# Performance work log

Measured on AMD Instinct MI355X. Metric: run time of the kernel, lower is better.

The kernel has to match this reference:

```python
"""One layer of a hybrid decoder trunk with parallel head groups (Hymba-style), followed by the final RMSNorm.

Inputs:
  x   (BATCH, SEQ, D_MODEL) float32  residual stream
  mem (BATCH, MEM_LEN, D_MODEL) float32  fixed memory tokens
  plus learned parameters (see setup_inputs).
Output: (BATCH, SEQ, D_MODEL).

Per layer:
  1. x += W_out( concat[ norm(dilated-window attention heads), norm(short gated conv channels) ] ),
     with both head groups cut from ONE combined input projection of rmsnorm(x).
  2. x += 4-head cross-attention from rmsnorm(x) into rmsnorm(mem).
  3. x += squared-ReLU MLP(rmsnorm(x)).
Then a final RMSNorm.
"""
import math
import jax, jax.numpy as jnp
from jax import lax

D_MODEL = 1024
BATCH = 8
SEQ = 4096
DEPTH = 1

MEM_LEN = 256
ATT_WIDTH = D_MODEL // 2
HEAD_DIM = 64
N_ATT_HEADS = ATT_WIDTH // HEAD_DIM
CONV_WIDTH = D_MODEL - ATT_WIDTH
CONV_K = 3
DILATED_PATTERNS = ((128, 1), (512, 4), (2048, 16))
N_MEM_HEADS = 4
MEM_HEAD_DIM = D_MODEL // N_MEM_HEADS
D_FF = 4 * D_MODEL
NORM_EPS = 1e-6
NEG_INF = -1e30
IN_COLS = 3 * ATT_WIDTH + 3 * CONV_WIDTH


def rms_norm(x, g):
    xf = x.astype(jnp.float32)
    y = xf * lax.rsqrt(jnp.mean(xf * xf, axis=-1, keepdims=True) + NORM_EPS)
    return (y * g.astype(jnp.float32)).astype(x.dtype)


def dilated_window_attention(q, k, v, window, dilation):
    """Causal dilated sliding-window attention, NoPE.
    q, k, v: (B, S, H, E). Query t attends to keys t - j*dilation, j = 0..window//dilation.
    Keys are gathered by stride: positions are regrouped by residue mod dilation, giving
    subsequences on which the pattern is a plain causal band of window//dilation steps,
    evaluated as banded blocks (current block + previous block).
    Returns output (B, S, H, E) and log softmax denominator (B, S, H) in float32."""
    b, s, h, e = q.shape
    steps = window // dilation
    span = steps * dilation
    s_pad = -(-s // span) * span
    nb = s_pad // span
    pad = ((0, 0), (0, s_pad - s), (0, 0), (0, 0))

    def blocks(t):
        return jnp.pad(t, pad).reshape(b, nb, steps, dilation, h, e)

    def with_prev(t):
        prev = jnp.pad(t, ((0, 0), (1, 0), (0, 0), (0, 0), (0, 0), (0, 0)))[:, :-1]
        return jnp.concatenate([prev, t], axis=2)

    qb = blocks(q)
    kk = with_prev(blocks(k))
    vv = with_prev(blocks(v))
    scale = 1.0 / math.sqrt(e)
    scores = jnp.einsum('bnqrhe,bnkrhe->bnrhqk', qb, kk).astype(jnp.float32) * scale
    i = jnp.arange(steps)[:, None]
    j = jnp.arange(2 * steps)[None, :]
    band = (j >= i) & (j <= i + steps)
    has_prev = (jnp.arange(nb) > 0)[:, None, None]
    valid = band[None] & (has_prev | (j[None] >= steps))
    scores = jnp.where(valid[None, :, None, None], scores, NEG_INF)
    lse = jax.nn.logsumexp(scores, axis=-1)
    p = jnp.exp(scores - lse[..., None]).astype(v.dtype)
    o = jnp.einsum('bnrhqk,bnkrhe->bnqrhe', p, vv)
    o = o.reshape(b, s_pad, h, e)[:, :s]
    lse = jnp.transpose(lse, (0, 1, 4, 2, 3)).reshape(b, s_pad, h)[:, :s]
    return o, lse


def short_gated_conv(bg, cg, xc, conv_w):
    """y = B * causal_depthwise_conv3(C * x); inputs (B, S, CONV_WIDTH), conv_w (CONV_K, CONV_WIDTH)."""
    u = cg * xc
    up = jnp.pad(u, ((0, 0), (CONV_K - 1, 0), (0, 0)))
    s = u.shape[1]
    conv = sum(up[:, tap:tap + s] * conv_w[tap] for tap in range(CONV_K))
    return bg * conv


def hybrid_mixer(h, w_in, conv_w, g_attn_out, g_conv_out, w_out):
    b, s, _ = h.shape
    proj = h @ w_in
    q, k, v, bg, cg, xc = jnp.split(proj, 6, axis=-1)
    q = q.reshape(b, s, N_ATT_HEADS, HEAD_DIM)
    k = k.reshape(b, s, N_ATT_HEADS, HEAD_DIM)
    v = v.reshape(b, s, N_ATT_HEADS, HEAD_DIM)
    outs, lses = [], []
    for window, dilation in DILATED_PATTERNS:
        o, lse = dilated_window_attention(q, k, v, window, dilation)
        outs.append(o)
        lses.append(lse)
    mix_w = jax.nn.softmax(jnp.stack(lses, axis=0), axis=0)
    attn = jnp.einsum('pbsh,pbshe->bshe', mix_w, jnp.stack(outs, axis=0).astype(jnp.float32))
    attn = attn.astype(h.dtype).reshape(b, s, ATT_WIDTH)
    conv = short_gated_conv(bg, cg, xc, conv_w)
    merged = jnp.concatenate([rms_norm(attn, g_attn_out), rms_norm(conv, g_conv_out)], axis=-1)
    return merged @ w_out


def memory_cross_attention(h, mem_n, w_q_mem, w_kv_mem, w_o_mem):
    b, s, _ = h.shape
    q = (h @ w_q_mem).reshape(b, s, N_MEM_HEADS, MEM_HEAD_DIM)
    kv = mem_n @ w_kv_mem
    k, v = jnp.split(kv, 2, axis=-1)
    k = k.reshape(b, MEM_LEN, N_MEM_HEADS, MEM_HEAD_DIM)
    v = v.reshape(b, MEM_LEN, N_MEM_HEADS, MEM_HEAD_DIM)
    scores = jnp.einsum('bshe,bmhe->bhsm', q, k).astype(jnp.float32) / math.sqrt(MEM_HEAD_DIM)
    p = jax.nn.softmax(scores, axis=-1).astype(v.dtype)
    o = jnp.einsum('bhsm,bmhe->bshe', p, v).reshape(b, s, D_MODEL)
    return o @ w_o_mem


def squared_relu_mlp(h, w_up, w_down):
    a = jax.nn.relu(h @ w_up)
    return (a * a) @ w_down


def setup_inputs(seed: int = 0) -> dict:
    key = jax.random.key(seed)
    ks = jax.random.split(key, 17)
    f32 = jnp.float32

    def dense(k, fan_in, shape, gain=1.0):
        return jax.random.normal(k, shape, f32) * (gain * fan_in ** -0.5)

    def gain(k, n):
        return 1.0 + 0.02 * jax.random.normal(k, (n,), f32)

    return {
        "x": jax.random.normal(ks[0], (BATCH, SEQ, D_MODEL), f32),
        "mem": jax.random.normal(ks[1], (BATCH, MEM_LEN, D_MODEL), f32),
        "g_mix": gain(ks[2], D_MODEL),
        "w_in": dense(ks[3], D_MODEL, (D_MODEL, IN_COLS)),
        "conv_w": dense(ks[4], CONV_K, (CONV_K, CONV_WIDTH)),
        "g_attn_out": gain(ks[5], ATT_WIDTH),
        "g_conv_out": gain(ks[6], CONV_WIDTH),
        "w_out": dense(ks[7], D_MODEL, (D_MODEL, D_MODEL), 0.5),
        "g_xattn": gain(ks[8], D_MODEL),
        "g_mem": gain(ks[9], D_MODEL),
        "w_q_mem": dense(ks[10], D_MODEL, (D_MODEL, D_MODEL)),
        "w_kv_mem": dense(ks[11], D_MODEL, (D_MODEL, 2 * D_MODEL)),
        "w_o_mem": dense(ks[12], D_MODEL, (D_MODEL, D_MODEL), 0.5),
        "g_mlp": gain(ks[13], D_MODEL),
        "w_up": dense(ks[14], D_MODEL, (D_MODEL, D_FF)),
        "w_down": dense(ks[15], D_FF, (D_FF, D_MODEL), 0.5),
        "g_final": gain(ks[16], D_MODEL),
    }


def reference(x, mem, g_mix, w_in, conv_w, g_attn_out, g_conv_out, w_out,
              g_xattn, g_mem, w_q_mem, w_kv_mem, w_o_mem,
              g_mlp, w_up, w_down, g_final):
    for _ in range(DEPTH):
        x = x + hybrid_mixer(rms_norm(x, g_mix), w_in, conv_w, g_attn_out, g_conv_out, w_out)
        x = x + memory_cross_attention(rms_norm(x, g_xattn), rms_norm(mem, g_mem),
                                       w_q_mem, w_kv_mem, w_o_mem)
        x = x + squared_relu_mlp(rms_norm(x, g_mlp), w_up, w_down)
    return rms_norm(x, g_final)
```

## Files before the change

kernel.hip:

```cpp
#include <hip/hip_runtime.h>
#include <hip/hip_cooperative_groups.h>
#include <cstdio>
#include <cstdint>
namespace cg = cooperative_groups;

#ifndef N_LAUNCHES
#define N_LAUNCHES 1
#endif
#ifndef NAIVE_ATTN
#define NAIVE_ATTN 0
#endif

namespace pg8 {
#define PG8_LAS __attribute__((address_space(3)))
typedef unsigned short bf16_t;
typedef short bf16x8 __attribute__((ext_vector_type(8)));
typedef float f32x4 __attribute__((ext_vector_type(4)));
typedef unsigned u32x4 __attribute__((ext_vector_type(4)));
constexpr int BM = 256, BK = 64, HALF = 128, HTB = HALF * BK * 2  , STAGE_BYTES = 8 * HTB, NXCD = 8, WGM = 8;

__host__ __device__ __forceinline__ int lds_byte(int r, int c) { const int st = (r >> 4) * 2 + (c >> 5), rr = r & 15, cc = c & 31, ob = rr * 64 + cc * 2; return st * 1024 + (ob ^ (((ob >> 9) & 1) << 5)); }
__host__ __device__ __forceinline__ void stage_rc(int b, int& R, int& C) { const int st = b / 1024, sb = b % 1024, swz = sb ^ (((sb >> 9) & 1) << 5); R = (st >> 1) * 16 + swz / 64; C = (st & 1) * 32 + (swz % 64) / 2; }
__host__ __device__ __forceinline__ int perm32(int rho) { const int n = rho >> 4, i = rho & 15; return 8 * (i >> 2) + 4 * n + (i & 3); }

// ... 19 lines not shown
__device__ __forceinline__ void row_scales(const float* SS, int row0, int fq, float (&rs)[2][4]) {
    f32x4 t[2][4];
#pragma unroll
    for (int ai = 0; ai < 2; ++ai)
#pragma unroll
        for (int m = 0; m < 4; ++m) t[ai][m] = *(const f32x4*)(SS + (size_t)(row0 + ai * HALF + m * 16) * 16 + fq * 4);
#pragma unroll
    for (int ai = 0; ai < 2; ++ai)
#pragma unroll
        for (int m = 0; m < 4; ++m) { float s = (t[ai][m][0] + t[ai][m][1]) + (t[ai][m][2] + t[ai][m][3]); s += __shfl_xor(s, 16); s += __shfl_xor(s, 32); rs[ai][m] = __builtin_amdgcn_rsqf(s * (1.0f / 1024.0f) + 1e-6f); }
}
struct EpiStore {
    static constexpr bool PERM = true, AFTER_DRAIN = false;
    bf16_t* O; int ldc; int npn_scaled; float scale0;
    __device__ __forceinline__ void operator()(f32x4 (&acc)[2][2][4][2], const Unit& u, int wr, int wc, int fr, int fq) const {
        const int row0 = u.pm * BM + wr * 64 + fr, col0 = u.pn * BM + wc * 32 + 8 * fq;
        const float sc = (u.pn < npn_scaled) ? scale0 : 1.0f;
#pragma unroll
        for (int ai = 0; ai < 2; ++ai)
#pragma unroll
            for (int m = 0; m < 4; ++m) { bf16_t* rowp = O + (size_t)(row0 + ai * HALF + m * 16) * ldc + col0;
#pragma unroll
                for (int bj = 0; bj < 2; ++bj) *(u32x4*)(rowp + bj * HALF) = pack8(acc[ai][bj][m][0] * sc, acc[ai][bj][m][1] * sc); }
    }
};
template <bool BASE_BF16> struct EpiResid {
    static constexpr bool PERM = true, AFTER_DRAIN = false;
    const void* base; float* out; bf16_t* xb; float* SS;
    __device__ __forceinline__ void operator()(f32x4 (&acc)[2][2][4][2], const Unit& u, int wr, int wc, int fr, int fq) const {
        const int row0 = u.pm * BM + wr * 64 + fr, col0 = u.pn * BM + wc * 32 + 8 * fq;
#pragma unroll
        for (int ai = 0; ai < 2; ++ai) {
            u32x4 wb[4][2]; f32x4 fb[4][2][2];
#pragma unroll
            for (int m = 0; m < 4; ++m)
#pragma unroll
                for (int bj = 0; bj < 2; ++bj) { const size_t off = (size_t)(row0 + ai * HALF + m * 16) * 1024 + col0 + bj * HALF;
                    if (BASE_BF16) wb[m][bj] = *(const u32x4*)((const bf16_t*)base + off);
                    else { fb[m][bj][0] = *(const f32x4*)((const float*)base + off); fb[m][bj][1] = *(const f32x4*)((const float*)base + off + 4); } }
#pragma unroll
            for (int m = 0; m < 4; ++m) { const int row = row0 + ai * HALF + m * 16; float ss = 0.f;
#pragma unroll
                for (int bj = 0; bj < 2; ++bj) { const size_t off = (size_t)row * 1024 + col0 + bj * HALF;
                    f32x4 b0, b1;
                    if (BASE_BF16) { const u32x4 w = wb[m][bj];
                        b0 = (f32x4){__uint_as_float(w.x << 16), __uint_as_float(w.x & 0xffff0000u), __uint_as_float(w.y << 16), __uint_as_float(w.y & 0xffff0000u)};
// ... 253 lines not shown
struct SchedMt {
    int G, c; const char* KV; const char* WqS;
    __device__ __forceinline__ bool next(int i, pg8::Unit& u) const { const int L = i * G + c; if (L >= 128) return false; const int b = L >> 4, h = (L >> 2) & 3, pn = L & 3;
        u.pm = b * 4 + h; u.pn = pn; u.a = KV + ((size_t)(b * 256) * 2048 + h * 256) * 2; u.b = WqS + ((size_t)pn * 256 * 1024 + h * 256) * 2; return true; }
    __device__ __forceinline__ void a_ready(const pg8::Unit&) const {}
    __device__ __forceinline__ void done(const pg8::Unit&) const {}
};
struct SchedNt {
    int G, c; const char* KV; const char* WoT;
    __device__ __forceinline__ bool next(int i, pg8::Unit& u) const { const int L = i * G + ((c + G / 2) % G); if (L >= 128) return false; const int b = L >> 4, pmc = (L >> 2) & 3, h = L & 3;
        u.pm = b * 4 + pmc; u.pn = h; u.a = WoT + ((size_t)pmc * 256 * 1024 + h * 256) * 2; u.b = KV + ((size_t)(b * 256) * 2048 + 1024 + h * 256) * 2; return true; }
    __device__ __forceinline__ void a_ready(const pg8::Unit&) const {}
    __device__ __forceinline__ void done(const pg8::Unit&) const {}
};

constexpr int NB = 8, SEQ = 4096, DM = 1024, MTOK = NB * SEQ, MEMLEN = 256, MMEM = NB * MEMLEN, INC = 3072, FF = 4096, AW = 512;
constexpr float EPS = 1e-6f, LOG2E = 1.4426950408889634f;
constexpr int NWAVES = 8;
constexpr size_t MiB = 1u << 20;
constexpr size_t WS_WIN = 1 * MiB, WS_WOUT = 7 * MiB, WS_WQS = 9 * MiB, WS_WKV = 11 * MiB, WS_WO = 15 * MiB, WS_WUP = 17 * MiB, WS_WDN = 25 * MiB;
constexpr size_t WS_MEMN = 33 * MiB, WS_KV = 37 * MiB, WS_MT = 45 * MiB, WS_NT = 61 * MiB, WS_SS1 = 77 * MiB, WS_SS2 = 79 * MiB;
constexpr size_t WS_H1 = 96 * MiB;
constexpr size_t WS_PROJ = 160 * MiB;
constexpr int HIDP = 4096 + 64;
constexpr size_t WS_MRG = 358 * MiB;
constexpr size_t WS_HID = 96 * MiB;
constexpr size_t WS_LSE = 82 * MiB;
constexpr size_t WS_OP01 = 96 * MiB;
constexpr size_t WS_OP2 = 422 * MiB;
constexpr size_t WS_END = 454 * MiB;
static_assert(WS_HID + (size_t)MTOK * HIDP * 2 <= WS_MRG && WS_MRG + (size_t)MTOK * 1024 * 2 <= WS_OP2 && WS_OP2 + (size_t)MTOK * AW * 2 <= WS_END, "d_ws map");
constexpr int RING_BYTES = 131072, XCH_OFF = RING_BYTES, LDS_BYTES = RING_BYTES + 8192 + 4096;

#define LAS __attribute__((address_space(3)))
typedef unsigned short bf16;
typedef float f32x4 __attribute__((ext_vector_type(4)));
typedef unsigned u32x4 __attribute__((ext_vector_type(4)));
typedef unsigned u32x2 __attribute__((ext_vector_type(2)));
#define LDS_WAIT() asm volatile("s_waitcnt lgkmcnt(0)" ::: "memory")
__device__ __forceinline__ unsigned f2bf(float f) { unsigned u = __builtin_bit_cast(unsigned, f); return (u + 0x7fffu + ((u >> 16) & 1u)) >> 16; }
__device__ __forceinline__ unsigned pk2(float lo, float hi) { return f2bf(lo) | (f2bf(hi) << 16); }
__device__ __forceinline__ float bf2f(unsigned v) { return __uint_as_float(v << 16); }
__device__ __forceinline__ float wave_sum(float v) {
#pragma unroll
    for (int o = 1; o < 64; o <<= 1) v += __shfl_xor(v, o);
    return v;
// ... 57 lines not shown
    constexpr int NITEMS = I_IN + I_OUT + I_KV + I_O + I_UP + I_DN;
    const bool rows_first = (wave & 1) != 0;
    if (rows_first) p0_rows(a, gw, NGW, lane);
    for (int it = gw; it < NITEMS; it += NGW) {
        int r = it;
        if (r < I_IN) { p0_transpose_item(a.in[I_WIN], 1024, 3072, (bf16*)(ws + WS_WIN), nullptr, scr, r, lane); continue; } r -= I_IN;
        if (r < I_OUT) { p0_transpose_item(a.in[I_WOUT], 1024, 1024, (bf16*)(ws + WS_WOUT), nullptr, scr, r, lane); continue; } r -= I_OUT;
        if (r < I_KV) { p0_transpose_item(a.in[I_WKV], 1024, 2048, (bf16*)(ws + WS_WKV), nullptr, scr, r, lane); continue; } r -= I_KV;
        if (r < I_O) { p0_transpose_item(a.in[I_WO], 1024, 1024, (bf16*)(ws + WS_WO), nullptr, scr, r, lane); continue; } r -= I_O;
        if (r < I_UP) { p0_transpose_item(a.in[I_WUP], 1024, 4096, (bf16*)(ws + WS_WUP), a.in[I_GMLP], scr, r, lane); continue; } r -= I_UP;
        p0_transpose_item(a.in[I_WDN], 4096, 1024, (bf16*)(ws + WS_WDN), nullptr, scr, r, lane);
    }
    for (int c = gw; c < 1024; c += NGW) { const float g = a.in[I_GX][c]; const f32x4* wr_ = (const f32x4*)(a.in[I_WQ] + (size_t)c * 1024) + lane; u32x2* o8 = (u32x2*)((bf16*)(ws + WS_WQS) + (size_t)c * 1024) + lane;
#pragma unroll
        for (int j = 0; j < 4; ++j) { const f32x4 v = wr_[64 * j]; u32x2 o; o.x = pk2(v[0] * g, v[1] * g); o.y = pk2(v[2] * g, v[3] * g); o8[64 * j] = o; } }
    for (int m = gw; m < MMEM; m += NGW) rms_row_to_bf16(a.in[I_MEM] + (size_t)m * 1024, a.in[I_GMEM], (bf16*)(ws + WS_MEMN) + (size_t)m * 1024, lane);
    if (!rows_first) p0_rows(a, gw, NGW, lane);
}

__device__ __forceinline__ void unpack8(const u32x4 w, float (&f)[8]) {
#pragma unroll
    for (int i = 0; i < 4; ++i) { f[2 * i] = __uint_as_float(w[i] << 16); f[2 * i + 1] = __uint_as_float(w[i] & 0xffff0000u); }
}
__device__ __forceinline__ void conv_part(const bf16* proj, const float* conv_w, const float* g_c, bf16* merged, int token, int lane) {
    const int t = token & (SEQ - 1); const bf16* prow = proj + (size_t)token * INC; const int c0 = 8 * lane;
    float bg[8], cg0[8], xc0[8], cg1[8], xc1[8], cg2[8], xc2[8];
    unpack8(*(const u32x4*)(prow + 1536 + c0), bg); unpack8(*(const u32x4*)(prow + 2048 + c0), cg0); unpack8(*(const u32x4*)(prow + 2560 + c0), xc0);
    const u32x4 z = {0u, 0u, 0u, 0u};
    unpack8(t >= 1 ? *(const u32x4*)(prow - INC + 2048 + c0) : z, cg1); unpack8(t >= 1 ? *(const u32x4*)(prow - INC + 2560 + c0) : z, xc1);
    unpack8(t >= 2 ? *(const u32x4*)(prow - 2 * INC + 2048 + c0) : z, cg2); unpack8(t >= 2 ? *(const u32x4*)(prow - 2 * INC + 2560 + c0) : z, xc2);
    float y[8]; float ss = 0.f;
#pragma unroll
    for (int e = 0; e < 8; ++e) { const float w0 = conv_w[c0 + e], w1 = conv_w[512 + c0 + e], w2 = conv_w[1024 + c0 + e];
        y[e] = bg[e] * (w0 * (cg2[e] * xc2[e]) + w1 * (cg1[e] * xc1[e]) + w2 * (cg0[e] * xc0[e])); ss += y[e] * y[e]; }
    const float rs = 1.0f / sqrtf(wave_sum(ss) * (1.0f / 512.0f) + EPS);
    u32x4 o;
#pragma unroll
    for (int i = 0; i < 4; ++i) o[i] = pk2(y[2 * i] * rs * g_c[c0 + 2 * i], y[2 * i + 1] * rs * g_c[c0 + 2 * i + 1]);
    *(u32x4*)(merged + (size_t)token * 1024 + 512 + c0) = o;
}
__device__ __forceinline__ void p2_naive(const bf16* proj, const float* conv_w, const float* g_a, const float* g_c, bf16* merged, int gw, int NGW, int lane) {
    for (int token = gw; token < MTOK; token += NGW) {
        const int t = token & (SEQ - 1); const bf16* prow = proj + (size_t)token * INC;
        float oh[8]; float ssa = 0.f;
#pragma unroll
        for (int h = 0; h < 8; ++h) {
            const float q = bf2f(prow[h * 64 + lane]);
            float m = -1.0e30f, l = 0.f, o = 0.f;
#pragma unroll 1
            for (int p = 0; p < 3; ++p) {
                const int jmax = min(128, t >> (2 * p)); const size_t step = (size_t)INC << (2 * p);
                const bf16* kp = prow + 512 + h * 64 + lane;
#pragma unroll 2
                for (int j = 0; j <= jmax; ++j) {
                    const float kd = bf2f(kp[0]), vd = bf2f(kp[512]); kp -= step;
                    const float s = wave_sum(q * kd);
                    const float mn = fmaxf(m, s), f = exp2f(m - mn), pe = exp2f(s - mn);
                    l = l * f + pe; o = o * f + pe * vd; m = mn;
                }
            }
            o = o / l; oh[h] = o; ssa += o * o;
        }
        const float rs = 1.0f / sqrtf(wave_sum(ssa) * (1.0f / 512.0f) + EPS);
#pragma unroll
        for (int h = 0; h < 8; ++h) merged[(size_t)token * 1024 + h * 64 + lane] = (bf16)f2bf(oh[h] * rs * g_a[h * 64 + lane]);
        conv_part(proj, conv_w, g_c, merged, token, lane);
    }
}

typedef float f32x16 __attribute__((ext_vector_type(16)));
typedef short bf16x8 __attribute__((ext_vector_type(8)));
typedef short s16x4 __attribute__((ext_vector_type(4)));
__device__ __forceinline__ float swap32_max(float v) { auto rr = __builtin_amdgcn_permlane32_swap(__float_as_uint(v), __float_as_uint(v), false, false); return fmaxf(__uint_as_float(rr[0]), __uint_as_float(rr[1])); }
__device__ __forceinline__ float swap32_sum(float v) { auto rr = __builtin_amdgcn_permlane32_swap(__float_as_uint(v), __float_as_uint(v), false, false); return __uint_as_float(rr[0]) + __uint_as_float(rr[1]); }
__device__ __forceinline__ s16x4 vtr(const LAS unsigned char* p) { return __builtin_bit_cast(s16x4, __builtin_amdgcn_ds_read_tr16_b64_v4i16((LAS s16x4*)p)); }
__device__ __forceinline__ bf16x8 packp(const f32x16& p, int b) { u32x4 w; w.x = pg8::cvt_pk_bf16(p[b], p[b + 1]); w.y = pg8::cvt_pk_bf16(p[b + 2], p[b + 3]); w.z = pg8::cvt_pk_bf16(p[b + 4], p[b + 5]); w.w = pg8::cvt_pk_bf16(p[b + 6], p[b + 7]); return __builtin_bit_cast(bf16x8, w); }

__device__ __forceinline__ void p2_attn(const bf16* proj, const float* conv_w, const float* g_a, const float* g_c, bf16* merged, LAS unsigned char* lds, int G, int bx, int wave, int lane) {
    const int r32 = lane & 31, hi = lane >> 5, h = wave;
    LAS unsigned char* vbuf = lds + wave * 4096;
    LAS float* ssq = (LAS float*)(lds + 32768);
    const int vw_off = ((lane & 7) >> 2) * 2048 + (lane >> 3) * 64 + (lane & 3) * 16;
    const int vr_off = (4 * hi + ((lane & 15) >> 2)) * 64 + ((lane >> 4) & 1) * 32 + (lane & 3) * 8;
    int it = 0;
#pragma unroll 1
    for (int L = bx; L < 1024; L += G, ++it) {
        const int xcd = L & 7, w = L >> 3, r = w & 15, span = (w >> 4) * 8 + xcd, b = span >> 3, s = span & 7;
        const int base_t = s * 512 + r;
        const bf16* pb = proj + (size_t)b * SEQ * INC;
        bf16x8 qf[4];
        { const bf16* qrow = pb + (size_t)(base_t + 16 * r32) * INC + h * 64 + hi * 8;
#pragma unroll
          for (int d0 = 0; d0 < 4; ++d0) qf[d0] = *(const bf16x8*)(qrow + d0 * 16); }
        f32x16 o0 = {0.f}, o1 = {0.f};
#pragma unroll
        for (int i = 0; i < 16; ++i) { o0[i] = 0.f; o1[i] = 0.f; }
        float m_run = -1.0e20f, l = 0.f;
#pragma unroll 1
        for (int p = 0; p < 3; ++p) {
            const int dsh = 4 - 2 * p, dil = 1 << dsh, qs = 1 << (2 * p), ntile = (p == 0) ? 5 : (p == 1) ? 8 : 20;
            const int emin = -(base_t >> dsh);
            const int ehi = qs * r32, elo = max(ehi - 128, emin);
            const unsigned rng = (unsigned)(ehi - elo);
            int c = max(0, (emin + 128) >> 5);
            bf16x8 kf[4]; u32x4 vv[4];
#define P2_LOAD(cc) do { const int e0_ = -128 + 32 * (cc); \
                { int tk = base_t + (e0_ + r32) * dil; tk = min(max(tk, 0), SEQ - 1); const bf16* kp = pb + (size_t)tk * INC + 512 + h * 64 + hi * 8; \
                  _Pragma("unroll") for (int d0 = 0; d0 < 4; ++d0) kf[d0] = *(const bf16x8*)(kp + d0 * 16); } \
                _Pragma("unroll") for (int j = 0; j < 4; ++j) { int tv = base_t + (e0_ + (lane >> 3) + 8 * j) * dil; tv = min(max(tv, 0), SEQ - 1); \
                  vv[j] = *(const u32x4*)(pb + (size_t)tv * INC + 1024 + h * 64 + (lane & 7) * 8); } } while (0)
            P2_LOAD(c);
#pragma unroll 1
            for (; c < ntile; ++c) {
                bf16x8 kc[4]; u32x4 vc[4];
#pragma unroll
                for (int j = 0; j < 4; ++j) { kc[j] = kf[j]; vc[j] = vv[j]; }
                if (c + 1 < ntile) P2_LOAD(c + 1);
                f32x16 pt;
#pragma unroll
                for (int i = 0; i < 16; ++i) pt[i] = 0.f;
#pragma unroll
                for (int d0 = 0; d0 < 4; ++d0) pt = __builtin_amdgcn_mfma_f32_32x32x16_bf16(kc[d0], qf[d0], pt, 0, 0, 0);
                const int x = -128 + 32 * c - elo + 4 * hi;
                float mx = -1.0e30f;
#pragma unroll
                for (int i = 0; i < 16; ++i) { const unsigned y = (unsigned)(x + (i & 3) + 8 * (i >> 2)); pt[i] = (y <= rng) ? pt[i] : -1.0e30f; mx = fmaxf(mx, pt[i]); }
                mx = swap32_max(mx);
                const float mn = fmaxf(m_run, mx), f = exp2f(m_run - mn); m_run = mn;
                float rsum = 0.f;
#pragma unroll
                for (int i = 0; i < 16; ++i) { pt[i] = exp2f(pt[i] - mn); rsum += pt[i]; }
                l = l * f + rsum;
#pragma unroll
                for (int i = 0; i < 16; ++i) { o0[i] *= f; o1[i] *= f; }
#pragma unroll
                for (int j = 0; j < 4; ++j) *(LAS u32x4*)(vbuf + vw_off + j * 512) = vc[j];
                const bf16x8 pf0 = packp(pt, 0), pf1 = packp(pt, 8);
#pragma unroll
                for (int ks = 0; ks < 2; ++ks) {
                    const s16x4 a0 = vtr(vbuf + vr_off + ks * 1024), a1 = vtr(vbuf + vr_off + ks * 1024 + 512);
                    const s16x4 b0 = vtr(vbuf + vr_off + 2048 + ks * 1024), b1 = vtr(vbuf + vr_off + 2048 + ks * 1024 + 512);
                    const bf16x8 v0 = {a0[0], a0[1], a0[2], a0[3], a1[0], a1[1], a1[2], a1[3]}, v1 = {b0[0], b0[1], b0[2], b0[3], b1[0], b1[1], b1[2], b1[3]};
                    o0 = __builtin_amdgcn_mfma_f32_32x32x16_bf16(v0, ks ? pf1 : pf0, o0, 0, 0, 0);
                    o1 = __builtin_amdgcn_mfma_f32_32x32x16_bf16(v1, ks ? pf1 : pf0, o1, 0, 0, 0);
                }
            }
#undef P2_LOAD
        }
        l = swap32_sum(l);
        const float inv = 1.0f / l;
        float ss = 0.f;
#pragma unroll
        for (int i = 0; i < 16; ++i) { o0[i] *= inv; o1[i] *= inv; ss += o0[i] * o0[i] + o1[i] * o1[i]; }
        ss = swap32_sum(ss);
        LAS float* sq = ssq + (it & 1) * 256;
        if (hi == 0) sq[h * 32 + r32] = ss;
        __syncthreads();
        float tot = 0.f;
#pragma unroll
        for (int hh = 0; hh < 8; ++hh) tot += sq[hh * 32 + r32];
        const float rs = 1.0f / sqrtf(tot * (1.0f / 512.0f) + EPS);
        const size_t token = (size_t)b * SEQ + base_t + 16 * r32;
        bf16* mrow = merged + token * 1024 + h * 64 + 4 * hi;
        const float* gp = g_a + h * 64 + 4 * hi;
#pragma unroll
        for (int g4 = 0; g4 < 4; ++g4) {
            const f32x4 ga = *(const f32x4*)(gp + 8 * g4), gb = *(const f32x4*)(gp + 32 + 8 * g4);
            u32x2 wa, wb;
            wa.x = pg8::cvt_pk_bf16(o0[4 * g4] * rs * ga[0], o0[4 * g4 + 1] * rs * ga[1]); wa.y = pg8::cvt_pk_bf16(o0[4 * g4 + 2] * rs * ga[2], o0[4 * g4 + 3] * rs * ga[3]);
            wb.x = pg8::cvt_pk_bf16(o1[4 * g4] * rs * gb[0], o1[4 * g4 + 1] * rs * gb[1]); wb.y = pg8::cvt_pk_bf16(o1[4 * g4 + 2] * rs * gb[2], o1[4 * g4 + 3] * rs * gb[3]);
            *(u32x2*)(mrow + 8 * g4) = wa; *(u32x2*)(mrow + 32 + 8 * g4) = wb;
        }
#pragma unroll 1
        for (int k = 0; k < 4; ++k) conv_part(proj, conv_w, g_c, merged, (int)((size_t)b * SEQ + base_t + 16 * (wave * 4 + k)), lane);
    }
}

constexpr int P2_UNITS = 3072, P2_KIMG = 0, P2_VIMG = 49152, P2_STAGE = 98304;
struct P2Unit { const bf16* pb; int h, p, dil, r, m0; size_t tokbase; };
__device__ __forceinline__ P2Unit p2_decode(int L, const bf16* proj) {
    P2Unit u; const int xcd = L & 7, idx = L >> 3, b = idx / 48, rem = idx % 48, uu = rem & 15; u.p = rem >> 4; u.h = xcd;
    const int dsh = 2 * u.p; u.dil = 1 << dsh; const int chunk = uu & ((16 >> dsh) - 1); u.r = uu >> (4 - dsh); u.m0 = chunk * 256;
    u.pb = proj + (size_t)b * SEQ * INC; u.tokbase = (size_t)b * SEQ; return u;
}
__device__ __forceinline__ void p2a_attn(const bf16* proj, bf16* op01, bf16* op2, float* lse, LAS unsigned char* lds, int G, int bx, int wave, int tid) {
    const int lane = tid & 63, r32 = lane & 31, hi = lane >> 5;
    const int vr_off = (4 * hi + ((lane & 15) >> 2)) * 64 + ((lane >> 4) & 1) * 32 + (lane & 3) * 8;
    u32x4 kreg[6], vreg[6], qn[4];
    LAS unsigned char* stage = lds + P2_STAGE + wave * 4096;
#define P2A_ISSUE(LL) do { const P2Unit un = p2_decode((LL), proj); \
        _Pragma("unroll") for (int j = 0; j < 4; ++j) { const int row = (lane >> 3) + 8 * j; \
          qn[j] = *(const u32x4*)(un.pb + (size_t)((un.m0 + 32 * wave + row) * un.dil + un.r) * INC + un.h * 64 + (lane & 7) * 8); } \
        _Pragma("unroll") for (int j = 0; j < 6; ++j) { const int q = tid + 512 * j, row = q >> 3, ch = q & 7; const int pos = max(un.m0 - 128 + row, 0); \
          const bf16* kp = un.pb + (size_t)(pos * un.dil + un.r) * INC + 512 + un.h * 64 + ch * 8; kreg[j] = *(const u32x4*)kp; vreg[j] = *(const u32x4*)(kp + 512); } } while (0)
    const int xcd_ = bx & 7, cl = bx >> 3;
    const bool g256 = (G == 256);
    const int ncl = g256 ? 32 : (G + 7 - xcd_) / 8;
    const int cnt = g256 ? (cl < 8 ? 9 : 13) : (384 - cl + ncl - 1) / ncl;
#define P2A_IDX(k) ((g256 && (k) >= 9) ? 288 + 24 * ((k) - 9) + (cl - 8) : ncl * (k) + cl)
    if (cnt > 0) P2A_ISSUE(P2A_IDX(0) * 8 + xcd_);
#pragma unroll 1
    for (int k = 0; k < cnt; ++k) {
        const int L = P2A_IDX(k) * 8 + xcd_;
        const P2Unit u = p2_decode(L, proj);
        __syncthreads();
#pragma unroll
        for (int j = 0; j < 6; ++j) { const int q = tid + 512 * j, row = q >> 3, ch = q & 7;
            *(LAS u32x4*)(lds + P2_KIMG + row * 128 + ((ch ^ (row & 7)) * 16)) = kreg[j];
            *(LAS u32x4*)(lds + P2_VIMG + (row >> 5) * 4096 + (ch >> 2) * 2048 + (row & 31) * 64 + (ch & 3) * 16) = vreg[j]; }
#pragma unroll
        for (int j = 0; j < 4; ++j) { const int row = (lane >> 3) + 8 * j; *(LAS u32x4*)(stage + row * 128 + (((lane & 7) ^ (row & 7)) * 16)) = qn[j]; }
        asm volatile("" ::: "memory");
        bf16x8 qf[4];
#pragma unroll
        for (int d0 = 0; d0 < 4; ++d0) qf[d0] = *(const LAS bf16x8*)(stage + r32 * 128 + (((2 * d0 + hi) ^ (r32 & 7)) * 16));
        __syncthreads();
        if (k + 1 < cnt) P2A_ISSUE(P2A_IDX(k + 1) * 8 + xcd_);
// ... 51 lines not shown
        const float inv = 1.0f / l;
        const size_t token = u.tokbase + (size_t)(u.m0 + 32 * wave + r32) * u.dil + u.r;
        bf16* obase = (u.p == 2 ? op2 : op01 + (size_t)u.p * MTOK * AW) + u.h * 64 + (lane & 7) * 8;
#pragma unroll
        for (int g4 = 0; g4 < 4; ++g4) {
            u32x2 wa, wb;
            wa.x = pg8::cvt_pk_bf16(o0[4 * g4] * inv, o0[4 * g4 + 1] * inv); wa.y = pg8::cvt_pk_bf16(o0[4 * g4 + 2] * inv, o0[4 * g4 + 3] * inv);
            wb.x = pg8::cvt_pk_bf16(o1[4 * g4] * inv, o1[4 * g4 + 1] * inv); wb.y = pg8::cvt_pk_bf16(o1[4 * g4 + 2] * inv, o1[4 * g4 + 3] * inv);
            *(LAS u32x2*)(stage + r32 * 128 + ((g4 ^ (r32 & 7)) * 16) + 8 * hi) = wa;
            *(LAS u32x2*)(stage + r32 * 128 + (((4 + g4) ^ (r32 & 7)) * 16) + 8 * hi) = wb;
        }
        asm volatile("" ::: "memory");
#pragma unroll
        for (int j = 0; j < 4; ++j) { const int row = (lane >> 3) + 8 * j;
            const u32x4 v = *(const LAS u32x4*)(stage + row * 128 + (((lane & 7) ^ (row & 7)) * 16));
            *(u32x4*)(obase + (u.tokbase + (size_t)(u.m0 + 32 * wave + row) * u.dil + u.r) * AW) = v; }
        if (hi == 0) lse[((size_t)u.p * MTOK + token) * 8 + u.h] = m_run + __builtin_amdgcn_logf(l);
    }
#undef P2A_ISSUE
#undef P2A_IDX
}
struct P3Tok { float l0, l1, l2; u32x4 a0, a1, a2, bg, cg0, xc0, cg1, xc1, cg2, xc2; };
__device__ __forceinline__ void p3_load(P3Tok& k, const bf16* proj, const bf16* op01, const bf16* op2, const float* lse, int token, int lane) {
    const int hh = lane >> 3, c0 = 8 * lane, t = token & (SEQ - 1); const bf16* prow = proj + (size_t)token * INC; const u32x4 z = {0u, 0u, 0u, 0u};
    k.l0 = __builtin_nontemporal_load(lse + (size_t)token * 8 + hh); k.l1 = __builtin_nontemporal_load(lse + ((size_t)MTOK + token) * 8 + hh); k.l2 = __builtin_nontemporal_load(lse + ((size_t)2 * MTOK + token) * 8 + hh);
    k.a0 = __builtin_nontemporal_load((const u32x4*)(op01 + (size_t)token * AW + c0)); k.a1 = __builtin_nontemporal_load((const u32x4*)(op01 + ((size_t)MTOK + token) * AW + c0)); k.a2 = __builtin_nontemporal_load((const u32x4*)(op2 + (size_t)token * AW + c0));
    k.bg = *(const u32x4*)(prow + 1536 + c0); k.cg0 = *(const u32x4*)(prow + 2048 + c0); k.xc0 = *(const u32x4*)(prow + 2560 + c0);
    k.cg1 = t >= 1 ? *(const u32x4*)(prow - INC + 2048 + c0) : z; k.xc1 = t >= 1 ? *(const u32x4*)(prow - INC + 2560 + c0) : z;
    k.cg2 = t >= 2 ? *(const u32x4*)(prow - 2 * INC + 2048 + c0) : z; k.xc2 = t >= 2 ? *(const u32x4*)(prow - 2 * INC + 2560 + c0) : z;
}
__device__ __forceinline__ void p3_compute(const P3Tok& k, const float* conv_w, const float* g_a, const float* g_c, bf16* merged, int token, int lane) {
    const int c0 = 8 * lane;
    const float mx = fmaxf(k.l0, fmaxf(k.l1, k.l2));
    float w0 = __builtin_amdgcn_exp2f(k.l0 - mx), w1 = __builtin_amdgcn_exp2f(k.l1 - mx), w2 = __builtin_amdgcn_exp2f(k.l2 - mx);
    const float winv = 1.0f / (w0 + w1 + w2); w0 *= winv; w1 *= winv; w2 *= winv;
    float a0[8], a1[8], a2[8], bg[8], cg0[8], xc0[8], cg1[8], xc1[8], cg2[8], xc2[8];
    unpack8(k.a0, a0); unpack8(k.a1, a1); unpack8(k.a2, a2); unpack8(k.bg, bg); unpack8(k.cg0, cg0); unpack8(k.xc0, xc0); unpack8(k.cg1, cg1); unpack8(k.xc1, xc1); unpack8(k.cg2, cg2); unpack8(k.xc2, xc2);
    float y[8], yc[8]; float ss = 0.f, sc = 0.f;
#pragma unroll
    for (int e = 0; e < 8; ++e) { y[e] = w0 * a0[e] + w1 * a1[e] + w2 * a2[e]; ss += y[e] * y[e];
        const float cw0 = conv_w[c0 + e], cw1 = conv_w[512 + c0 + e], cw2 = conv_w[1024 + c0 + e];
        yc[e] = bg[e] * (cw0 * (cg2[e] * xc2[e]) + cw1 * (cg1[e] * xc1[e]) + cw2 * (cg0[e] * xc0[e])); sc += yc[e] * yc[e]; }
#pragma unroll
    for (int o = 1; o < 64; o <<= 1) { ss += __shfl_xor(ss, o); sc += __shfl_xor(sc, o); }
    const float rs = 1.0f / sqrtf(ss * (1.0f / 512.0f) + EPS), rc = 1.0f / sqrtf(sc * (1.0f / 512.0f) + EPS);
    u32x4 o, oc;
#pragma unroll
    for (int i = 0; i < 4; ++i) { o[i] = pk2(y[2 * i] * rs * g_a[c0 + 2 * i], y[2 * i + 1] * rs * g_a[c0 + 2 * i + 1]); oc[i] = pk2(yc[2 * i] * rc * g_c[c0 + 2 * i], yc[2 * i + 1] * rc * g_c[c0 + 2 * i + 1]); }
    *(u32x4*)(merged + (size_t)token * 1024 + c0) = o; *(u32x4*)(merged + (size_t)token * 1024 + 512 + c0) = oc;
}
__device__ __forceinline__ void p3_merge(const bf16* proj, const bf16* op01, const bf16* op2, const float* lse, const float* conv_w, const float* g_a, const float* g_c, bf16* merged, int gw, int NGW, int lane) {
#pragma unroll 1
// ... 93 lines not shown
#define NREP(k) ((k) == DUP_PHASE ? 2 : 1)
__global__ void __launch_bounds__(NWAVES * 64, 2) mega(Args a) {
    extern __shared__ __attribute__((aligned(16))) unsigned char lds_raw[];
    LAS unsigned char* lds = (LAS unsigned char*)lds_raw;
    const int wave = __builtin_amdgcn_readfirstlane((int)threadIdx.x >> 6);
#define LANE() ({ int t_ = threadIdx.x; asm volatile("" : "+v"(t_)); t_ & 63; })
    const int G = gridDim.x, bx = blockIdx.x;
    const int gw = bx * NWAVES + wave, NGW = G * NWAVES;
    unsigned char* ws = a.ws;
    const int lo = a.ph_lo, hi = a.ph_hi;
    if (lo < 0) cg::this_grid().sync();
    volatile LAS unsigned* MISC = (volatile LAS unsigned*)(lds + XCH_OFF + 8192);
    if (threadIdx.x < 64) MISC[threadIdx.x] = 0u;
    __syncthreads();
    XcdBarrier bar; bar.bar = (unsigned*)ws; bar.x = 0; bar.st = nullptr;
    if (hi - lo > 1) bar = xcd_barrier_post((unsigned*)ws, MISC + 8);
#define IN(k) (lo <= (k) && (k) < hi)
#define SEAM(k) do { if (IN(k) && IN((k) + 1)) xcd_barrier(bar); } while (0)
    bf16* const H1 = (bf16*)(ws + WS_H1); bf16* const PROJ = (bf16*)(ws + WS_PROJ); bf16* const MRG = (bf16*)(ws + WS_MRG); bf16* const HID = (bf16*)(ws + WS_HID);
    bf16* const KV = (bf16*)(ws + WS_KV); bf16* const MT = (bf16*)(ws + WS_MT); bf16* const NT = (bf16*)(ws + WS_NT);
    float* const SS1 = (float*)(ws + WS_SS1); float* const SS2 = (float*)(ws + WS_SS2);

    enum { PH_PRO = 0, PH_PROJ, PH_ATTN, PH_MERGE, PH_WOUT, PH_S, PH_PN, PH_UP, PH_DOWN, PH_FINAL };
    bf16* const OP01 = (bf16*)(ws + WS_OP01); bf16* const OP2 = (bf16*)(ws + WS_OP2); float* const LSE = (float*)(ws + WS_LSE);
    if (IN(PH_PRO)) for (int rep = 0; rep < NREP(PH_PRO); ++rep) { p0_prologue(a, lds, gw, NGW, wave, LANE()); __syncthreads(); }
    SEAM(PH_PRO);
    if (IN(PH_PROJ)) for (int rep = 0; rep < NREP(PH_PROJ); ++rep) {
        { pg8::Gemm g{1024, 1024, 1024}; SchedStd S; S.init(H1, 1024, ws + WS_WIN, 1024, MTOK, INC, G, bx); pg8::EpiStore E{PROJ, INC, 2, 0.125f * LOG2E};
          pg8::gemm_phase<pg8::EpiStore, SchedStd, true, true>(lds, g, S, E); }
    }
    SEAM(PH_PROJ);
    if (IN(PH_ATTN)) for (int rep = 0; rep < NREP(PH_ATTN); ++rep) {
        { pg8::Gemm g{1024, 1024, 1024}; SchedStd S; S.init(ws + WS_MEMN, 1024, ws + WS_WKV, 1024, MMEM, 2048, G, bx); pg8::EpiStore E{KV, 2048, 0, 1.0f};
          pg8::gemm_phase<pg8::EpiStore, SchedStd, true, true>(lds, g, S, E); }
        { int t_ = threadIdx.x; asm volatile("" : "+v"(t_)); p2a_attn(PROJ, OP01, OP2, LSE, lds, G, bx, wave, t_); }
    }
    SEAM(PH_ATTN);
    if (IN(PH_MERGE)) for (int rep = 0; rep < NREP(PH_MERGE); ++rep) {
        int k256 = 256; asm volatile("" : "+s"(k256));
        { pg8::Gemm g{k256, 2048, 1024}; SchedMt S{G, bx, (const char*)KV, (const char*)(ws + WS_WQS)}; pg8::EpiStore E{MT, 1024, 0, 1.0f};
          pg8::gemm_phase<pg8::EpiStore, SchedMt, true, true>(lds, g, S, E); }
        { pg8::Gemm g{k256, 1024, 2048}; SchedNt S{G, bx, (const char*)KV, (const char*)(ws + WS_WO)}; pg8::EpiStore E{NT, 1024, 0, 1.0f};
          pg8::gemm_phase<pg8::EpiStore, SchedNt, true, true>(lds, g, S, E); }
        p3_merge(PROJ, OP01, OP2, LSE, a.in[I_CONVW], a.in[I_GATT], a.in[I_GCONV], MRG, gw, NGW, LANE());
    }
    SEAM(PH_MERGE);
    if (IN(PH_WOUT)) for (int rep = 0; rep < NREP(PH_WOUT); ++rep) { pg8::Gemm g{1024, 1024, 1024}; SchedStd S; S.init(MRG, 1024, ws + WS_WOUT, 1024, MTOK, 1024, G, bx); pg8::EpiResid<false> E{a.in[I_X], nullptr, H1, SS1};
        pg8::gemm_phase<pg8::EpiResid<false>, SchedStd, false, true>(lds, g, S, E); }
    SEAM(PH_WOUT);
    if (IN(PH_S)) for (int rep = 0; rep < NREP(PH_S); ++rep) { pg8::Gemm g{1024, 1024, 1024}; SchedStd S; S.init(H1, 1024, MT, 1024, MTOK, 1024, G, bx, 4, (size_t)1024 * 1024 * 2); pg8::EpiSoftmax E{SS1, PROJ, (LAS float*)(lds + XCH_OFF)};
        pg8::gemm_phase<pg8::EpiSoftmax, SchedStd, true, true>(lds, g, S, E); }
    SEAM(PH_S);
    if (IN(PH_PN)) for (int rep = 0; rep < NREP(PH_PN); ++rep) { pg8::Gemm g{1024, 1024, 1024}; SchedStd S; S.init(PROJ, 1024, NT, 1024, MTOK, 1024, G, bx, 4, (size_t)1024 * 1024 * 2); pg8::EpiResid<true> E{H1, nullptr, MRG, SS2};
        pg8::gemm_phase<pg8::EpiResid<true>, SchedStd, true, true>(lds, g, S, E); }
    SEAM(PH_PN);
    if (IN(PH_UP)) for (int rep = 0; rep < NREP(PH_UP); ++rep) { pg8::Gemm g{1024, 1024, 1024}; SchedStd S; S.init(MRG, 1024, ws + WS_WUP, 1024, MTOK, FF, G, bx); pg8::EpiRelu2 E{SS2, HID, HIDP};
        pg8::gemm_phase<pg8::EpiRelu2, SchedStd, true, true>(lds, g, S, E); }
    SEAM(PH_UP);
// ... 40 lines not shown
```

Baseline: 1.122 ms.

## Store projected Q/K/V head-major in separate planes for attention

A new projection epilogue writes the attention Q, K and V columns into per-(batch, head) contiguous planes of 64-wide rows, and packs the conv columns into a narrower 1536-wide buffer. The attention kernel and the merge loads are re-indexed to use these layouts. The aim is contiguous, dense reads of K/V rows in attention instead of 128-byte slices strided by the 3072-wide projection row. The scattered epilogue stores may coalesce less well, and a new workspace region is added. Dead naive and old attention paths are removed.

```diff
diff --git a/kernel.hip b/kernel.hip
--- a/kernel.hip
+++ b/kernel.hip
@@ -65,6 +65,33 @@
             for (int m = 0; m < 4; ++m) { bf16_t* rowp = O + (size_t)(row0 + ai * HALF + m * 16) * ldc + col0;
 #pragma unroll
                 for (int bj = 0; bj < 2; ++bj) *(u32x4*)(rowp + bj * HALF) = pack8(acc[ai][bj][m][0] * sc, acc[ai][bj][m][1] * sc); }
+    }
+};
+struct EpiProj {
+    static constexpr bool PERM = true, AFTER_DRAIN = false;
+    bf16_t* PC; bf16_t* QKV; float scale0;
+    __device__ __forceinline__ void operator()(f32x4 (&acc)[2][2][4][2], const Unit& u, int wr, int wc, int fr, int fq) const {
+        const int row0 = u.pm * BM + wr * 64 + fr;
+        if (u.pn >= 6) {
+            const int col0 = (u.pn - 6) * BM + wc * 32 + 8 * fq;
+#pragma unroll
+            for (int ai = 0; ai < 2; ++ai)
+#pragma unroll
+                for (int m = 0; m < 4; ++m) { bf16_t* rowp = PC + (size_t)(row0 + ai * HALF + m * 16) * 1536 + col0;
+#pragma unroll
+                    for (int bj = 0; bj < 2; ++bj) *(u32x4*)(rowp + bj * HALF) = pack8(acc[ai][bj][m][0], acc[ai][bj][m][1]); }
+        } else {
+            const float sc = (u.pn < 2) ? scale0 : 1.0f;
+            const int which = u.pn >> 1, d = (wc & 1) * 32 + 8 * fq;
+            bf16_t* base = QKV + (size_t)which * 32768 * 512 + d;
+#pragma unroll
+            for (int ai = 0; ai < 2; ++ai)
+#pragma unroll
+                for (int m = 0; m < 4; ++m) { const int row = row0 + ai * HALF + m * 16;
+#pragma unroll
+                    for (int bj = 0; bj < 2; ++bj) { const int h = 4 * (u.pn & 1) + 2 * bj + (wc >> 1);
+                        *(u32x4*)(base + ((size_t)((row >> 12) * 8 + h) * 4096 + (row & 4095)) * 64) = pack8(acc[ai][bj][m][0] * sc, acc[ai][bj][m][1] * sc); } }
+        }
     }
 };
 template <bool BASE_BF16> struct EpiResid {
@@ -364,6 +391,8 @@
 constexpr size_t WS_MEMN = 33 * MiB, WS_KV = 37 * MiB, WS_MT = 45 * MiB, WS_NT = 61 * MiB, WS_SS1 = 77 * MiB, WS_SS2 = 79 * MiB;
 constexpr size_t WS_H1 = 96 * MiB;
 constexpr size_t WS_PROJ = 160 * MiB;
+constexpr size_t WS_QKV = 256 * MiB;
+constexpr int CONVP = 1536;
 constexpr int HIDP = 4096 + 64;
 constexpr size_t WS_MRG = 358 * MiB;
 constexpr size_t WS_HID = 96 * MiB;
@@ -467,52 +496,6 @@
 #pragma unroll
     for (int i = 0; i < 4; ++i) { f[2 * i] = __uint_as_float(w[i] << 16); f[2 * i + 1] = __uint_as_float(w[i] & 0xffff0000u); }
 }
-__device__ __forceinline__ void conv_part(const bf16* proj, const float* conv_w, const float* g_c, bf16* merged, int token, int lane) {
-    const int t = token & (SEQ - 1); const bf16* prow = proj + (size_t)token * INC; const int c0 = 8 * lane;
-    float bg[8], cg0[8], xc0[8], cg1[8], xc1[8], cg2[8], xc2[8];
-    unpack8(*(const u32x4*)(prow + 1536 + c0), bg); unpack8(*(const u32x4*)(prow + 2048 + c0), cg0); unpack8(*(const u32x4*)(prow + 2560 + c0), xc0);
-    const u32x4 z = {0u, 0u, 0u, 0u};
-    unpack8(t >= 1 ? *(const u32x4*)(prow - INC + 2048 + c0) : z, cg1); unpack8(t >= 1 ? *(const u32x4*)(prow - INC + 2560 + c0) : z, xc1);
-    unpack8(t >= 2 ? *(const u32x4*)(prow - 2 * INC + 2048 + c0) : z, cg2); unpack8(t >= 2 ? *(const u32x4*)(prow - 2 * INC + 2560 + c0) : z, xc2);
-    float y[8]; float ss = 0.f;
-#pragma unroll
-    for (int e = 0; e < 8; ++e) { const float w0 = conv_w[c0 + e], w1 = conv_w[512 + c0 + e], w2 = conv_w[1024 + c0 + e];
-        y[e] = bg[e] * (w0 * (cg2[e] * xc2[e]) + w1 * (cg1[e] * xc1[e]) + w2 * (cg0[e] * xc0[e])); ss += y[e] * y[e]; }
-    const float rs = 1.0f / sqrtf(wave_sum(ss) * (1.0f / 512.0f) + EPS);
-    u32x4 o;
-#pragma unroll
-    for (int i = 0; i < 4; ++i) o[i] = pk2(y[2 * i] * rs * g_c[c0 + 2 * i], y[2 * i + 1] * rs * g_c[c0 + 2 * i + 1]);
-    *(u32x4*)(merged + (size_t)token * 1024 + 512 + c0) = o;
-}
-__device__ __forceinline__ void p2_naive(const bf16* proj, const float* conv_w, const float* g_a, const float* g_c, bf16* merged, int gw, int NGW, int lane) {
-    for (int token = gw; token < MTOK; token += NGW) {
-        const int t = token & (SEQ - 1); const bf16* prow = proj + (size_t)token * INC;
-        float oh[8]; float ssa = 0.f;
-#pragma unroll
-        for (int h = 0; h < 8; ++h) {
-            const float q = bf2f(prow[h * 64 + lane]);
-            float m = -1.0e30f, l = 0.f, o = 0.f;
-#pragma unroll 1
-            for (int p = 0; p < 3; ++p) {
-                const int jmax = min(128, t >> (2 * p)); const size_t step = (size_t)INC << (2 * p);
-                const bf16* kp = prow + 512 + h * 64 + lane;
-#pragma unroll 2
-                for (int j = 0; j <= jmax; ++j) {
-                    const float kd = bf2f(kp[0]), vd = bf2f(kp[512]); kp -= step;
-                    const float s = wave_sum(q * kd);
-                    const float mn = fmaxf(m, s), f = exp2f(m - mn), pe = exp2f(s - mn);
-                    l = l * f + pe; o = o * f + pe * vd; m = mn;
-                }
-            }
-            o = o / l; oh[h] = o; ssa += o * o;
-        }
-        const float rs = 1.0f / sqrtf(wave_sum(ssa) * (1.0f / 512.0f) + EPS);
-#pragma unroll
-        for (int h = 0; h < 8; ++h) merged[(size_t)token * 1024 + h * 64 + lane] = (bf16)f2bf(oh[h] * rs * g_a[h * 64 + lane]);
-        conv_part(proj, conv_w, g_c, merged, token, lane);
-    }
-}
-
 typedef float f32x16 __attribute__((ext_vector_type(16)));
 typedef short bf16x8 __attribute__((ext_vector_type(8)));
 typedef short s16x4 __attribute__((ext_vector_type(4)));
@@ -521,113 +504,14 @@
 __device__ __forceinline__ s16x4 vtr(const LAS unsigned char* p) { return __builtin_bit_cast(s16x4, __builtin_amdgcn_ds_read_tr16_b64_v4i16((LAS s16x4*)p)); }
 __device__ __forceinline__ bf16x8 packp(const f32x16& p, int b) { u32x4 w; w.x = pg8::cvt_pk_bf16(p[b], p[b + 1]); w.y = pg8::cvt_pk_bf16(p[b + 2], p[b + 3]); w.z = pg8::cvt_pk_bf16(p[b + 4], p[b + 5]); w.w = pg8::cvt_pk_bf16(p[b + 6], p[b + 7]); return __builtin_bit_cast(bf16x8, w); }
 
-__device__ __forceinline__ void p2_attn(const bf16* proj, const float* conv_w, const float* g_a, const float* g_c, bf16* merged, LAS unsigned char* lds, int G, int bx, int wave, int lane) {
-    const int r32 = lane & 31, hi = lane >> 5, h = wave;
-    LAS unsigned char* vbuf = lds + wave * 4096;
-    LAS float* ssq = (LAS float*)(lds + 32768);
-    const int vw_off = ((lane & 7) >> 2) * 2048 + (lane >> 3) * 64 + (lane & 3) * 16;
-    const int vr_off = (4 * hi + ((lane & 15) >> 2)) * 64 + ((lane >> 4) & 1) * 32 + (lane & 3) * 8;
-    int it = 0;
-#pragma unroll 1
-    for (int L = bx; L < 1024; L += G, ++it) {
-        const int xcd = L & 7, w = L >> 3, r = w & 15, span = (w >> 4) * 8 + xcd, b = span >> 3, s = span & 7;
-        const int base_t = s * 512 + r;
-        const bf16* pb = proj + (size_t)b * SEQ * INC;
-        bf16x8 qf[4];
-        { const bf16* qrow = pb + (size_t)(base_t + 16 * r32) * INC + h * 64 + hi * 8;
-#pragma unroll
-          for (int d0 = 0; d0 < 4; ++d0) qf[d0] = *(const bf16x8*)(qrow + d0 * 16); }
-        f32x16 o0 = {0.f}, o1 = {0.f};
-#pragma unroll
-        for (int i = 0; i < 16; ++i) { o0[i] = 0.f; o1[i] = 0.f; }
-        float m_run = -1.0e20f, l = 0.f;
-#pragma unroll 1
-        for (int p = 0; p < 3; ++p) {
-            const int dsh = 4 - 2 * p, dil = 1 << dsh, qs = 1 << (2 * p), ntile = (p == 0) ? 5 : (p == 1) ? 8 : 20;
-            const int emin = -(base_t >> dsh);
-            const int ehi = qs * r32, elo = max(ehi - 128, emin);
-            const unsigned rng = (unsigned)(ehi - elo);
-            int c = max(0, (emin + 128) >> 5);
-            bf16x8 kf[4]; u32x4 vv[4];
-#define P2_LOAD(cc) do { const int e0_ = -128 + 32 * (cc); \
-                { int tk = base_t + (e0_ + r32) * dil; tk = min(max(tk, 0), SEQ - 1); const bf16* kp = pb + (size_t)tk * INC + 512 + h * 64 + hi * 8; \
-                  _Pragma("unroll") for (int d0 = 0; d0 < 4; ++d0) kf[d0] = *(const bf16x8*)(kp + d0 * 16); } \
-                _Pragma("unroll") for (int j = 0; j < 4; ++j) { int tv = base_t + (e0_ + (lane >> 3) + 8 * j) * dil; tv = min(max(tv, 0), SEQ - 1); \
-                  vv[j] = *(const u32x4*)(pb + (size_t)tv * INC + 1024 + h * 64 + (lane & 7) * 8); } } while (0)
-            P2_LOAD(c);
-#pragma unroll 1
-            for (; c < ntile; ++c) {
-                bf16x8 kc[4]; u32x4 vc[4];
-#pragma unroll
-                for (int j = 0; j < 4; ++j) { kc[j] = kf[j]; vc[j] = vv[j]; }
-                if (c + 1 < ntile) P2_LOAD(c + 1);
-                f32x16 pt;
-#pragma unroll
-                for (int i = 0; i < 16; ++i) pt[i] = 0.f;
-#pragma unroll
-                for (int d0 = 0; d0 < 4; ++d0) pt = __builtin_amdgcn_mfma_f32_32x32x16_bf16(kc[d0], qf[d0], pt, 0, 0, 0);
-                const int x = -128 + 32 * c - elo + 4 * hi;
-                float mx = -1.0e30f;
-#pragma unroll
-                for (int i = 0; i < 16; ++i) { const unsigned y = (unsigned)(x + (i & 3) + 8 * (i >> 2)); pt[i] = (y <= rng) ? pt[i] : -1.0e30f; mx = fmaxf(mx, pt[i]); }
-                mx = swap32_max(mx);
-                const float mn = fmaxf(m_run, mx), f = exp2f(m_run - mn); m_run = mn;
-                float rsum = 0.f;
-#pragma unroll
-                for (int i = 0; i < 16; ++i) { pt[i] = exp2f(pt[i] - mn); rsum += pt[i]; }
-                l = l * f + rsum;
-#pragma unroll
-                for (int i = 0; i < 16; ++i) { o0[i] *= f; o1[i] *= f; }
-#pragma unroll
-                for (int j = 0; j < 4; ++j) *(LAS u32x4*)(vbuf + vw_off + j * 512) = vc[j];
-                const bf16x8 pf0 = packp(pt, 0), pf1 = packp(pt, 8);
-#pragma unroll
-                for (int ks = 0; ks < 2; ++ks) {
-                    const s16x4 a0 = vtr(vbuf + vr_off + ks * 1024), a1 = vtr(vbuf + vr_off + ks * 1024 + 512);
-                    const s16x4 b0 = vtr(vbuf + vr_off + 2048 + ks * 1024), b1 = vtr(vbuf + vr_off + 2048 + ks * 1024 + 512);
-                    const bf16x8 v0 = {a0[0], a0[1], a0[2], a0[3], a1[0], a1[1], a1[2], a1[3]}, v1 = {b0[0], b0[1], b0[2], b0[3], b1[0], b1[1], b1[2], b1[3]};
-                    o0 = __builtin_amdgcn_mfma_f32_32x32x16_bf16(v0, ks ? pf1 : pf0, o0, 0, 0, 0);
-                    o1 = __builtin_amdgcn_mfma_f32_32x32x16_bf16(v1, ks ? pf1 : pf0, o1, 0, 0, 0);
-                }
-            }
-#undef P2_LOAD
-        }
-        l = swap32_sum(l);
-        const float inv = 1.0f / l;
-        float ss = 0.f;
-#pragma unroll
-        for (int i = 0; i < 16; ++i) { o0[i] *= inv; o1[i] *= inv; ss += o0[i] * o0[i] + o1[i] * o1[i]; }
-        ss = swap32_sum(ss);
-        LAS float* sq = ssq + (it & 1) * 256;
-        if (hi == 0) sq[h * 32 + r32] = ss;
-        __syncthreads();
-        float tot = 0.f;
-#pragma unroll
-        for (int hh = 0; hh < 8; ++hh) tot += sq[hh * 32 + r32];
-        const float rs = 1.0f / sqrtf(tot * (1.0f / 512.0f) + EPS);
-        const size_t token = (size_t)b * SEQ + base_t + 16 * r32;
-        bf16* mrow = merged + token * 1024 + h * 64 + 4 * hi;
-        const float* gp = g_a + h * 64 + 4 * hi;
-#pragma unroll
-        for (int g4 = 0; g4 < 4; ++g4) {
-            const f32x4 ga = *(const f32x4*)(gp + 8 * g4), gb = *(const f32x4*)(gp + 32 + 8 * g4);
-            u32x2 wa, wb;
-            wa.x = pg8::cvt_pk_bf16(o0[4 * g4] * rs * ga[0], o0[4 * g4 + 1] * rs * ga[1]); wa.y = pg8::cvt_pk_bf16(o0[4 * g4 + 2] * rs * ga[2], o0[4 * g4 + 3] * rs * ga[3]);
-            wb.x = pg8::cvt_pk_bf16(o1[4 * g4] * rs * gb[0], o1[4 * g4 + 1] * rs * gb[1]); wb.y = pg8::cvt_pk_bf16(o1[4 * g4 + 2] * rs * gb[2], o1[4 * g4 + 3] * rs * gb[3]);
-            *(u32x2*)(mrow + 8 * g4) = wa; *(u32x2*)(mrow + 32 + 8 * g4) = wb;
-        }
-#pragma unroll 1
-        for (int k = 0; k < 4; ++k) conv_part(proj, conv_w, g_c, merged, (int)((size_t)b * SEQ + base_t + 16 * (wave * 4 + k)), lane);
-    }
-}
-
 constexpr int P2_UNITS = 3072, P2_KIMG = 0, P2_VIMG = 49152, P2_STAGE = 98304;
 struct P2Unit { const bf16* pb; int h, p, dil, r, m0; size_t tokbase; };
 __device__ __forceinline__ P2Unit p2_decode(int L, const bf16* proj) {
     P2Unit u; const int xcd = L & 7, idx = L >> 3, b = idx / 48, rem = idx % 48, uu = rem & 15; u.p = rem >> 4; u.h = xcd;
     const int dsh = 2 * u.p; u.dil = 1 << dsh; const int chunk = uu & ((16 >> dsh) - 1); u.r = uu >> (4 - dsh); u.m0 = chunk * 256;
-    u.pb = proj + (size_t)b * SEQ * INC; u.tokbase = (size_t)b * SEQ; return u;
-}
+    u.pb = proj + (size_t)(b * 8 + u.h) * SEQ * 64; u.tokbase = (size_t)b * SEQ; return u;
+}
+constexpr size_t QKV_PLANE = (size_t)MTOK * AW;
 __device__ __forceinline__ void p2a_attn(const bf16* proj, bf16* op01, bf16* op2, float* lse, LAS unsigned char* lds, int G, int bx, int wave, int tid) {
     const int lane = tid & 63, r32 = lane & 31, hi = lane >> 5;
     const int vr_off = (4 * hi + ((lane & 15) >> 2)) * 64 + ((lane >> 4) & 1) * 32 + (lane & 3) * 8;
@@ -635,9 +519,9 @@
     LAS unsigned char* stage = lds + P2_STAGE + wave * 4096;
 #define P2A_ISSUE(LL) do { const P2Unit un = p2_decode((LL), proj); \
         _Pragma("unroll") for (int j = 0; j < 4; ++j) { const int row = (lane >> 3) + 8 * j; \
-          qn[j] = *(const u32x4*)(un.pb + (size_t)((un.m0 + 32 * wave + row) * un.dil + un.r) * INC + un.h * 64 + (lane & 7) * 8); } \
+          qn[j] = *(const u32x4*)(un.pb + (size_t)((un.m0 + 32 * wave + row) * un.dil + un.r) * 64 + (lane & 7) * 8); } \
         _Pragma("unroll") for (int j = 0; j < 6; ++j) { const int q = tid + 512 * j, row = q >> 3, ch = q & 7; const int pos = max(un.m0 - 128 + row, 0); \
-          const bf16* kp = un.pb + (size_t)(pos * un.dil + un.r) * INC + 512 + un.h * 64 + ch * 8; kreg[j] = *(const u32x4*)kp; vreg[j] = *(const u32x4*)(kp + 512); } } while (0)
+          const bf16* kp = un.pb + QKV_PLANE + (size_t)(pos * un.dil + un.r) * 64 + ch * 8; kreg[j] = *(const u32x4*)kp; vreg[j] = *(const u32x4*)(kp + QKV_PLANE); } } while (0)
     const int xcd_ = bx & 7, cl = bx >> 3;
     const bool g256 = (G == 256);
     const int ncl = g256 ? 32 : (G + 7 - xcd_) / 8;
@@ -735,12 +619,12 @@
 }
 struct P3Tok { float l0, l1, l2; u32x4 a0, a1, a2, bg, cg0, xc0, cg1, xc1, cg2, xc2; };
 __device__ __forceinline__ void p3_load(P3Tok& k, const bf16* proj, const bf16* op01, const bf16* op2, const float* lse, int token, int lane) {
-    const int hh = lane >> 3, c0 = 8 * lane, t = token & (SEQ - 1); const bf16* prow = proj + (size_t)token * INC; const u32x4 z = {0u, 0u, 0u, 0u};
+    const int hh = lane >> 3, c0 = 8 * lane, t = token & (SEQ - 1); const bf16* prow = proj + (size_t)token * CONVP; const u32x4 z = {0u, 0u, 0u, 0u};
     k.l0 = __builtin_nontemporal_load(lse + (size_t)token * 8 + hh); k.l1 = __builtin_nontemporal_load(lse + ((size_t)MTOK + token) * 8 + hh); k.l2 = __builtin_nontemporal_load(lse + ((size_t)2 * MTOK + token) * 8 + hh);
     k.a0 = __builtin_nontemporal_load((const u32x4*)(op01 + (size_t)token * AW + c0)); k.a1 = __builtin_nontemporal_load((const u32x4*)(op01 + ((size_t)MTOK + token) * AW + c0)); k.a2 = __builtin_nontemporal_load((const u32x4*)(op2 + (size_t)token * AW + c0));
-    k.bg = *(const u32x4*)(prow + 1536 + c0); k.cg0 = *(const u32x4*)(prow + 2048 + c0); k.xc0 = *(const u32x4*)(prow + 2560 + c0);
-    k.cg1 = t >= 1 ? *(const u32x4*)(prow - INC + 2048 + c0) : z; k.xc1 = t >= 1 ? *(const u32x4*)(prow - INC + 2560 + c0) : z;
-    k.cg2 = t >= 2 ? *(const u32x4*)(prow - 2 * INC + 2048 + c0) : z; k.xc2 = t >= 2 ? *(const u32x4*)(prow - 2 * INC + 2560 + c0) : z;
+    k.bg = *(const u32x4*)(prow + c0); k.cg0 = *(const u32x4*)(prow + 512 + c0); k.xc0 = *(const u32x4*)(prow + 1024 + c0);
+    k.cg1 = t >= 1 ? *(const u32x4*)(prow - CONVP + 512 + c0) : z; k.xc1 = t >= 1 ? *(const u32x4*)(prow - CONVP + 1024 + c0) : z;
+    k.cg2 = t >= 2 ? *(const u32x4*)(prow - 2 * CONVP + 512 + c0) : z; k.xc2 = t >= 2 ? *(const u32x4*)(prow - 2 * CONVP + 1024 + c0) : z;
 }
 __device__ __forceinline__ void p3_compute(const P3Tok& k, const float* conv_w, const float* g_a, const float* g_c, bf16* merged, int token, int lane) {
     const int c0 = 8 * lane;
@@ -880,18 +764,18 @@
     float* const SS1 = (float*)(ws + WS_SS1); float* const SS2 = (float*)(ws + WS_SS2);
 
     enum { PH_PRO = 0, PH_PROJ, PH_ATTN, PH_MERGE, PH_WOUT, PH_S, PH_PN, PH_UP, PH_DOWN, PH_FINAL };
-    bf16* const OP01 = (bf16*)(ws + WS_OP01); bf16* const OP2 = (bf16*)(ws + WS_OP2); float* const LSE = (float*)(ws + WS_LSE);
+    bf16* const QKVH = (bf16*)(ws + WS_QKV); bf16* const OP01 = (bf16*)(ws + WS_OP01); bf16* const OP2 = (bf16*)(ws + WS_OP2); float* const LSE = (float*)(ws + WS_LSE);
     if (IN(PH_PRO)) for (int rep = 0; rep < NREP(PH_PRO); ++rep) { p0_prologue(a, lds, gw, NGW, wave, LANE()); __syncthreads(); }
     SEAM(PH_PRO);
     if (IN(PH_PROJ)) for (int rep = 0; rep < NREP(PH_PROJ); ++rep) {
-        { pg8::Gemm g{1024, 1024, 1024}; SchedStd S; S.init(H1, 1024, ws + WS_WIN, 1024, MTOK, INC, G, bx); pg8::EpiStore E{PROJ, INC, 2, 0.125f * LOG2E};
-          pg8::gemm_phase<pg8::EpiStore, SchedStd, true, true>(lds, g, S, E); }
+        { pg8::Gemm g{1024, 1024, 1024}; SchedStd S; S.init(H1, 1024, ws + WS_WIN, 1024, MTOK, INC, G, bx); pg8::EpiProj E{PROJ, QKVH, 0.125f * LOG2E};
+          pg8::gemm_phase<pg8::EpiProj, SchedStd, true, true>(lds, g, S, E); }
     }
     SEAM(PH_PROJ);
     if (IN(PH_ATTN)) for (int rep = 0; rep < NREP(PH_ATTN); ++rep) {
         { pg8::Gemm g{1024, 1024, 1024}; SchedStd S; S.init(ws + WS_MEMN, 1024, ws + WS_WKV, 1024, MMEM, 2048, G, bx); pg8::EpiStore E{KV, 2048, 0, 1.0f};
           pg8::gemm_phase<pg8::EpiStore, SchedStd, true, true>(lds, g, S, E); }
-        { int t_ = threadIdx.x; asm volatile("" : "+v"(t_)); p2a_attn(PROJ, OP01, OP2, LSE, lds, G, bx, wave, t_); }
+        { int t_ = threadIdx.x; asm volatile("" : "+v"(t_)); p2a_attn(QKVH, OP01, OP2, LSE, lds, G, bx, wave, t_); }
     }
     SEAM(PH_ATTN);
     if (IN(PH_MERGE)) for (int rep = 0; rep < NREP(PH_MERGE); ++rep) {
```

Result: no change. 1.121 ms (-0.1%).
